# Optimization experiments

Measured on AMD Instinct MI355X. Metric: run time of the kernel, lower is better.

Reference implementation:

```python
"""Hybrid diffusion / flow-matching backbone layer (Hymba-style parallel head groups).

One trunk layer (DEPTH layers in general) over latent tokens with a context prefix
sharing the same layer weights. The mixing width is split into two head groups fed by
ONE combined input projection and merged by concatenation into ONE output projection:
  group A: multi-head latent attention (low-rank compressed q and kv, decoupled
           rotary key using 2-D axial rotary positions on the latent grid),
  group B: FNet Fourier mixing (real part of a 2-D DFT over positions x group channels)
           followed by a linear map.
Each group output is multiplied by a SiLU gate path of its own width (Mamba-block style).
adaLN modulation (shift, scale, gate) from SiLU(c) for latents and SiLU(c_ctx) for context;
post-normalisation with DeepNorm residual scaling.

Inputs:  x (BATCH, SEQ, D_MODEL), c (BATCH, D_MODEL), ctx (BATCH, CTX_LEN, D_MODEL),
         c_ctx (D_MODEL,), per-layer weights stacked over a leading DEPTH axis.
Output:  latent stream (BATCH, SEQ, D_MODEL).
"""
import math
import jax, jax.numpy as jnp
from jax import lax
import numpy as np

D_MODEL = 1024
BATCH = 16
SEQ = 4096
DEPTH = 1

CTX_LEN = 256
GRID_W = 64
MLA_HEADS = 8
NOPE_DIM = 64
ROPE_DIM = 32
V_DIM = 64
QK_DIM = NOPE_DIM + ROPE_DIM
Q_LORA = 256
KV_LORA = 128
MLA_WIDTH = MLA_HEADS * V_DIM
F_GROUPS = 4
F_GROUP_DIM = 128
F_WIDTH = F_GROUPS * F_GROUP_DIM
D_MIX = MLA_WIDTH + F_WIDTH
IN_SPLITS = (Q_LORA, KV_LORA, ROPE_DIM, MLA_WIDTH, F_WIDTH, F_WIDTH)
D_IN = sum(IN_SPLITS)
ROPE_BASE = 10000.0
Q_BLOCK = 128
LN_EPS = 1e-6
DEEPNORM_ALPHA = (2.0 * DEPTH) ** 0.25
DEEPNORM_BETA = (8.0 * DEPTH) ** -0.25


def _layer_norm(x, g=None, b=None):
    xf = x.astype(jnp.float32)
    mu = jnp.mean(xf, axis=-1, keepdims=True)
    var = jnp.mean(jnp.square(xf - mu), axis=-1, keepdims=True)
    y = (xf - mu) * lax.rsqrt(var + LN_EPS)
    if g is not None:
        y = y * g.astype(jnp.float32) + b.astype(jnp.float32)
    return y.astype(x.dtype)


def _rms_norm(x, g):
    xf = x.astype(jnp.float32)
    y = xf * lax.rsqrt(jnp.mean(jnp.square(xf), axis=-1, keepdims=True) + LN_EPS)
    return (y * g.astype(jnp.float32)).astype(x.dtype)


def _modulation(cvec, w_ada, b_ada):
    m = jax.nn.silu(cvec) @ w_ada + b_ada
    return jnp.split(m, 3, axis=-1)


def _axial_rope_tables(n_tokens, dtype):
    n_rows = n_tokens // GRID_W
    rows, cols = jnp.meshgrid(jnp.arange(n_rows), jnp.arange(GRID_W), indexing="ij")
    rows = rows.reshape(-1).astype(jnp.float32)
    cols = cols.reshape(-1).astype(jnp.float32)
    axis_dim = ROPE_DIM // 2
    inv_freq = ROPE_BASE ** (-jnp.arange(0, axis_dim, 2, dtype=jnp.float32) / axis_dim)
    ang = jnp.concatenate([rows[:, None] * inv_freq, cols[:, None] * inv_freq], axis=-1)
    ang = jnp.concatenate([ang, ang], axis=-1)
    return jnp.cos(ang).astype(dtype), jnp.sin(ang).astype(dtype)


def _apply_rope(x, cos, sin):
    half = x.shape[-1] // 2
    rot = jnp.concatenate([-x[..., half:], x[..., :half]], axis=-1)
    return x * cos + rot * sin


def _split_proj(h, w_in, b_in):
    proj = h @ w_in + b_in
    idx = [int(v) for v in np.cumsum(IN_SPLITS)[:-1]]
    return jnp.split(proj, idx, axis=-1)


def _mla_q(q_lat, q_norm_g, w_q_up):
    b, t, _ = q_lat.shape
    q = (_rms_norm(q_lat, q_norm_g) @ w_q_up).reshape(b, t, MLA_HEADS, QK_DIM)
    return q[..., :NOPE_DIM], q[..., NOPE_DIM:]


def _mla_kv(c_kv, kv_norm_g, w_kv_up):
    b, t, _ = c_kv.shape
    kv = (_rms_norm(c_kv, kv_norm_g) @ w_kv_up).reshape(b, t, MLA_HEADS, NOPE_DIM + V_DIM)
    return kv[..., :NOPE_DIM], kv[..., NOPE_DIM:]


def _assemble_k(k_nope, k_rope):
    b, t, h, _ = k_nope.shape
    return jnp.concatenate([k_nope, jnp.broadcast_to(k_rope[:, :, None, :], (b, t, h, ROPE_DIM))], axis=-1)


def _softmax_attend(q, k, v):
    s = jnp.einsum("bqhd,bkhd->bhqk", q, k).astype(jnp.float32) * (1.0 / math.sqrt(QK_DIM))
    p = jax.nn.softmax(s, axis=-1).astype(v.dtype)
    return jnp.einsum("bhqk,bkhv->bqhv", p, v)


def _latent_attention(q, k_lat, v_lat, k_ctx, v_ctx):
    b, s, h, d = q.shape
    k = jnp.concatenate([k_ctx, k_lat], axis=1)
    v = jnp.concatenate([v_ctx, v_lat], axis=1)
    qb = q.reshape(b, s // Q_BLOCK, Q_BLOCK, h, d).transpose(1, 0, 2, 3, 4)
    o = lax.map(lambda qi: _softmax_attend(qi, k, v), qb)
    return o.transpose(1, 0, 2, 3, 4).reshape(b, s, h * V_DIM)


def _fourier_mix(u, w_fourier, b_fourier):
    b, t, _ = u.shape
    ug = u.reshape(b, t, F_GROUPS, F_GROUP_DIM).astype(jnp.float32)
    z = jnp.fft.fft2(ug, axes=(1, 3), norm="ortho").real.astype(u.dtype).reshape(b, t, F_WIDTH)
    return z @ w_fourier + b_fourier


def _merge_out(attn, four, g_mla, g_f, w_out, b_out):
    y = jnp.concatenate([attn * jax.nn.silu(g_mla), four * jax.nn.silu(g_f)], axis=-1)
    return y @ w_out + b_out


def setup_inputs(seed: int = 0) -> dict:
    key = jax.random.key(seed)
    ks = jax.random.split(key, 20)
    f32 = jnp.float32
    nrm = lambda k, shape, s: jax.random.normal(k, shape, f32) * s
    return {
        "x": nrm(ks[0], (BATCH, SEQ, D_MODEL), 1.0),
        "c": nrm(ks[1], (BATCH, D_MODEL), 1.0),
        "ctx": nrm(ks[2], (BATCH, CTX_LEN, D_MODEL), 1.0),
        "c_ctx": nrm(ks[3], (D_MODEL,), 1.0),
        "w_ada": nrm(ks[4], (DEPTH, D_MODEL, 3 * D_MODEL), 0.5 * D_MODEL ** -0.5),
        "b_ada": nrm(ks[5], (DEPTH, 3 * D_MODEL), 0.02),
        "w_in": nrm(ks[6], (DEPTH, D_MODEL, D_IN), D_MODEL ** -0.5),
        "b_in": nrm(ks[7], (DEPTH, D_IN), 0.02),
        "q_norm_g": 1.0 + nrm(ks[8], (DEPTH, Q_LORA), 0.02),
        "w_q_up": nrm(ks[9], (DEPTH, Q_LORA, MLA_HEADS * QK_DIM), Q_LORA ** -0.5),
        "kv_norm_g": 1.0 + nrm(ks[10], (DEPTH, KV_LORA), 0.02),
        "w_kv_up": nrm(ks[11], (DEPTH, KV_LORA, MLA_HEADS * (NOPE_DIM + V_DIM)), KV_LORA ** -0.5),
        "w_fourier": nrm(ks[12], (DEPTH, F_WIDTH, F_WIDTH), F_WIDTH ** -0.5),
        "b_fourier": nrm(ks[13], (DEPTH, F_WIDTH), 0.02),
        "w_out": nrm(ks[14], (DEPTH, D_MIX, D_MODEL), DEEPNORM_BETA * D_MIX ** -0.5),
        "b_out": nrm(ks[15], (DEPTH, D_MODEL), 0.02),
        "post_ln_g": 1.0 + nrm(ks[16], (DEPTH, D_MODEL), 0.02),
        "post_ln_b": nrm(ks[17], (DEPTH, D_MODEL), 0.02),
    }


def reference(x, c, ctx, c_ctx, w_ada, b_ada, w_in, b_in, q_norm_g, w_q_up, kv_norm_g,
              w_kv_up, w_fourier, b_fourier, w_out, b_out, post_ln_g, post_ln_b):
    seq = x.shape[1]
    cos, sin = _axial_rope_tables(seq, x.dtype)
    cos_q, sin_q = cos[None, :, None, :], sin[None, :, None, :]
    cos_k, sin_k = cos[None], sin[None]
    for l in range(DEPTH):
        shift_x, scale_x, gate_x = _modulation(c, w_ada[l], b_ada[l])
        shift_c, scale_c, gate_c = _modulation(c_ctx, w_ada[l], b_ada[l])

        h_c = _layer_norm(ctx) * (1.0 + scale_c) + shift_c
        qlat_c, ckv_c, krope_c, gmla_c, fin_c, gf_c = _split_proj(h_c, w_in[l], b_in[l])
        knope_c, v_c = _mla_kv(ckv_c, kv_norm_g[l], w_kv_up[l])
        k_c = _assemble_k(knope_c, krope_c)

        h_x = _layer_norm(x) * (1.0 + scale_x[:, None, :]) + shift_x[:, None, :]
        qlat_x, ckv_x, krope_x, gmla_x, fin_x, gf_x = _split_proj(h_x, w_in[l], b_in[l])
        qnope_x, qrope_x = _mla_q(qlat_x, q_norm_g[l], w_q_up[l])
        q_x = jnp.concatenate([qnope_x, _apply_rope(qrope_x, cos_q, sin_q)], axis=-1)
        knope_x, v_x = _mla_kv(ckv_x, kv_norm_g[l], w_kv_up[l])
        k_x = _assemble_k(knope_x, _apply_rope(krope_x, cos_k, sin_k))
        attn_x = _latent_attention(q_x, k_x, v_x, k_c, v_c)
        four_x = _fourier_mix(fin_x, w_fourier[l], b_fourier[l])
        y_x = _merge_out(attn_x, four_x, gmla_x, gf_x, w_out[l], b_out[l])
        x_new = _layer_norm(DEEPNORM_ALPHA * x + gate_x[:, None, :] * y_x, post_ln_g[l], post_ln_b[l])

        if l + 1 < DEPTH:
            qnope_c, qrope_c = _mla_q(qlat_c, q_norm_g[l], w_q_up[l])
            q_c = jnp.concatenate([qnope_c, qrope_c], axis=-1)
            b, t, _ = ctx.shape
            attn_c = _softmax_attend(q_c, k_c, v_c).reshape(b, t, MLA_WIDTH)
            four_c = _fourier_mix(fin_c, w_fourier[l], b_fourier[l])
            y_c = _merge_out(attn_c, four_c, gmla_c, gf_c, w_out[l], b_out[l])
            ctx = _layer_norm(DEEPNORM_ALPHA * ctx + gate_c * y_c, post_ln_g[l], post_ln_b[l])
        x = x_new
    return x
```

## Files before the change

### kernel.hip

```cpp
#include <hip/hip_runtime.h>
#include <hip/hip_cooperative_groups.h>
#include <cstdio>
#include <cstdint>
namespace cg = cooperative_groups;

#define LAS __attribute__((address_space(3)))
typedef unsigned short bf16_t;
typedef short bf16x8 __attribute__((ext_vector_type(8)));
typedef short s16x4 __attribute__((ext_vector_type(4)));
typedef float f32x4 __attribute__((ext_vector_type(4)));
typedef float f32x16 __attribute__((ext_vector_type(16)));
typedef unsigned u32x4 __attribute__((ext_vector_type(4)));
typedef float f32x2_t __attribute__((ext_vector_type(2)));
typedef __bf16 bf16x2_t __attribute__((ext_vector_type(2)));

constexpr int NTHR = 512;
constexpr int LDS_BYTES = 147456;
constexpr int DM = 1024, BATCH = 16, SEQ = 4096, CTX = 256, NLAT = BATCH * SEQ  , NCTX = BATCH * CTX  , NROW = NLAT + NCTX  ;
constexpr int SKV = CTX + SEQ;
constexpr int NH = 8, DQK = 96, DV = 64, QW = NH * DQK  , VW = NH * DV  ;
constexpr float LN_EPS = 1e-6f;
constexpr float ALPHA = 1.189207115002721f;
constexpr float C2 = 1.4426950408889634f * 0.10206207261596577f;
constexpr float FNORM = 0.0013810679320049757f;
// ... 186 lines not shown
    for (int e = 0; e < 4; ++e) {
        const float p0 = __shfl_xor(v0[e], 32), p1 = __shfl_xor(v1[e], 32);
        v0[e] = v0[e] * c0[e] + sg * p0 * s0[e];
        v1[e] = v1[e] * c1[e] + sg * p1 * s1[e];
    }
}
__device__ __forceinline__ int krow_of(int row) {
    if (row < NLAT) return (row >> 12) * SKV + CTX + (row & 4095);
    const int r = row - NLAT; return (r >> 8) * SKV + (r & 255);
}
__device__ __forceinline__ float ssq8(const f32x4& v0, const f32x4& v1) { return (v0[0] * v0[0] + v0[1] * v0[1]) + (v0[2] * v0[2] + v0[3] * v0[3]) + (v1[0] * v1[0] + v1[1] * v1[1]) + (v1[2] * v1[2] + v1[3] * v1[3]); }

struct EpiIn {
    static constexpr bool PERM = true;
    unsigned char* ws;
    __device__ __forceinline__ void operator()(AccRef acc, const Unit& u, int wr, int wc, int fr, int fq) const {
        const int pn = u.pn, row0 = u.pm * 256 + wr * 64 + fr, colt = wc * 32 + 8 * fq;
        f32x4 bv[2][2];
#pragma unroll
        for (int bj = 0; bj < 2; ++bj)
#pragma unroll
            for (int n = 0; n < 2; ++n) bv[bj][n] = wsat<f32x4>(ws, (unsigned)WS_BIN2 + (unsigned)(pn * 256 + bj * 128 + colt + 4 * n) * 4u);
        if (pn == 0) {
#pragma unroll
            for (int ai = 0; ai < 2; ++ai)
#pragma unroll
                for (int m = 0; m < 4; ++m) { const int row = row0 + ai * 128 + m * 16; float ss = 0.f;
#pragma unroll
                    for (int bj = 0; bj < 2; ++bj) { const f32x4 v0 = acc[ai][bj][m][0] + bv[bj][0], v1 = acc[ai][bj][m][1] + bv[bj][1];
                        ss += ssq8(v0, v1);
                        wsat<u32x4>(ws, (unsigned)WS_QLAT + (unsigned)(row * 256 + bj * 128 + colt) * 2u) = pack8(v0, v1); }
                    ss += __shfl_xor(ss, 16); ss += __shfl_xor(ss, 32);
                    if (fq == 0) wsat<float>(ws, (unsigned)WS_QSS + (unsigned)(row * 4 + wc) * 4u) = ss; }
        } else if (pn == 1) {
#pragma unroll
            for (int ai = 0; ai < 2; ++ai)
#pragma unroll
                for (int m = 0; m < 4; ++m) { const int row = row0 + ai * 128 + m * 16;
                    { const f32x4 v0 = acc[ai][0][m][0] + bv[0][0], v1 = acc[ai][0][m][1] + bv[0][1];
                      float ss = ssq8(v0, v1);
                      wsat<u32x4>(ws, (unsigned)WS_CKV + (unsigned)(row * 128 + colt) * 2u) = pack8(v0, v1);
                      ss += __shfl_xor(ss, 16); ss += __shfl_xor(ss, 32);
                      if (fq == 0) wsat<float>(ws, (unsigned)WS_KSS + (unsigned)(row * 4 + wc) * 4u) = ss; }
                    if (wc == 0) {
                        f32x4 v0 = acc[ai][1][m][0] + bv[1][0], v1 = acc[ai][1][m][1] + bv[1][1];
                        if (u.pm < 256) rope8(v0, v1, row & 4095, fq, ws);
                        const u32x4 w = pack8(v0, v1); const unsigned ko = (unsigned)WS_K + (unsigned)(krow_of(row) * QW + 64 + 8 * fq) * 2u;
#pragma unroll
                        for (int h = 0; h < NH; ++h) wsat<u32x4>(ws, ko + (unsigned)(h * DQK * 2)) = w;
                    } }
        } else {
            const int kind = (pn - 2) >> 1, cbase = ((pn - 2) & 1) * 256 + colt;
            const unsigned dbase = (unsigned)WS_SGM + (unsigned)kind * (unsigned)(WS_FIN - WS_SGM);
#pragma unroll
            for (int ai = 0; ai < 2; ++ai)
#pragma unroll
                for (int m = 0; m < 4; ++m) { const int row = row0 + ai * 128 + m * 16;
#pragma unroll
                    for (int bj = 0; bj < 2; ++bj) { f32x4 v0 = acc[ai][bj][m][0] + bv[bj][0], v1 = acc[ai][bj][m][1] + bv[bj][1];
                        if (kind != 1) { v0 = silu4(v0); v1 = silu4(v1); }
                        wsat<u32x4>(ws, dbase + (unsigned)(row * 512 + cbase + bj * 128) * 2u) = pack8(v0, v1); } }
        }
    }
};
struct EpiQ {
    static constexpr bool PERM = true;
    unsigned char* ws;
    __device__ __forceinline__ void operator()(AccRef acc, const Unit& u, int wr, int wc, int fr, int fq) const {
        const int pn = u.pn, row0 = u.pm * 256 + wr * 64 + fr, colt = wc * 32 + 8 * fq;
#pragma unroll
        for (int ai = 0; ai < 2; ++ai)
#pragma unroll
            for (int m = 0; m < 4; ++m) { const int row = row0 + ai * 128 + m * 16;
                const f32x4 q4 = wsat<f32x4>(ws, (unsigned)WS_QSS + (unsigned)row * 16u);
                const float rs = __builtin_amdgcn_rsqf(((q4[0] + q4[1]) + (q4[2] + q4[3])) * (1.f / 256.f) + LN_EPS) * C2;
#pragma unroll
                for (int bj = 0; bj < 2; ++bj) { f32x4 v0 = acc[ai][bj][m][0] * rs, v1 = acc[ai][bj][m][1] * rs;
                    if (pn < 2) { const int c = pn * 256 + bj * 128 + colt; wsat<u32x4>(ws, (unsigned)WS_Q + (unsigned)(row * QW + (c >> 6) * DQK + (c & 63)) * 2u) = pack8(v0, v1); }
                    else { rope8(v0, v1, row & 4095, fq, ws); wsat<u32x4>(ws, (unsigned)WS_Q + (unsigned)(row * QW + (4 * bj + wc) * DQK + 64 + 8 * fq) * 2u) = pack8(v0, v1); } } }
    }
};
struct EpiKV {
    static constexpr bool PERM = true;
    unsigned char* ws;
    __device__ __forceinline__ void operator()(AccRef acc, const Unit& u, int wr, int wc, int fr, int fq) const {
        const int pn = u.pn, row0 = u.pm * 256 + wr * 64 + fr, colt = wc * 32 + 8 * fq;
#pragma unroll
        for (int ai = 0; ai < 2; ++ai)
#pragma unroll
            for (int m = 0; m < 4; ++m) { const int row = row0 + ai * 128 + m * 16; const int kr = krow_of(row);
                const f32x4 q4 = wsat<f32x4>(ws, (unsigned)WS_KSS + (unsigned)row * 16u);
                const float rs = __builtin_amdgcn_rsqf(((q4[0] + q4[1]) + (q4[2] + q4[3])) * (1.f / 128.f) + LN_EPS);
#pragma unroll
                for (int bj = 0; bj < 2; ++bj) { const f32x4 v0 = acc[ai][bj][m][0] * rs, v1 = acc[ai][bj][m][1] * rs;
                    if (pn < 2) { const int c = pn * 256 + bj * 128 + colt; wsat<u32x4>(ws, (unsigned)WS_K + (unsigned)(kr * QW + (c >> 6) * DQK + (c & 63)) * 2u) = pack8(v0, v1); }
                    else { const int c = (pn - 2) * 256 + bj * 128 + colt; wsat<u32x4>(ws, (unsigned)WS_V + (unsigned)(kr * VW + c) * 2u) = pack8(v0, v1); } } }
    }
};
struct EpiF0 {
    static constexpr bool PERM = true;
    unsigned char* ws;
    __device__ __forceinline__ void operator()(AccRef acc, const Unit& u, int wr, int wc, int fr, int fq) const {
        const int bg = u.pn >> 4, bgrp = u.pn & 15;
        const unsigned base = (unsigned)WS_X + ((unsigned)((bg * 128 + wr * 64 + fr) * 64 + 4 * bgrp + (wc >> 1)) * 128u + 32u * (wc & 1) + 8u * fq) * 2u;
#pragma unroll
        for (int ai = 0; ai < 2; ++ai)
#pragma unroll
            for (int m = 0; m < 4; ++m)
#pragma unroll
                for (int bj = 0; bj < 2; ++bj)
                    wsat<u32x4>(ws, base + (unsigned)(((m * 16 * 64 + 2 * bj) * 128 + ai * 64) * 2)) = pack8(acc[ai][bj][m][0], acc[ai][bj][m][1]);
    }
};
struct EpiF1 {
    static constexpr bool PERM = true;
    unsigned char* ws;
    __device__ __forceinline__ void operator()(AccRef acc, const Unit& u, int wr, int wc, int fr, int fq) const {
        if (wr != 0) return;
        const int bg = u.pn >> 5, mq = u.pn & 31;
        const int b0 = 32 * (wc & 1) + 8 * fq;
        const unsigned base = (unsigned)WS_Y2 + ((unsigned)(((bg * 64 + fr) * 128 + 4 * mq + (wc >> 1)) * 2) * 64u + (unsigned)b0) * 2u;
        unsigned tbase = (unsigned)(fr * 64 + b0) * 4u; asm volatile("" : "+v"(tbase));
#pragma unroll
        for (int m = 0; m < 4; ++m)
#pragma unroll
            for (int n = 0; n < 2; ++n) {
                const unsigned to = tbase + (unsigned)((m * 16 * 64 + 4 * n) * 4);
                const f32x4 c = wsat<f32x4>(ws, (unsigned)WS_TWC + to), sn = wsat<f32x4>(ws, (unsigned)WS_TWS + to);
#pragma unroll
                for (int bj = 0; bj < 2; ++bj) {
                    const f32x4 re = acc[0][bj][m][n], im = acc[1][bj][m][n]; const f32x4 orr = re * c + im * sn, oi = im * c - re * sn;
                    const unsigned off = base + (unsigned)(((m * 16 * 128 + 2 * bj) * 2 * 64 + 4 * n) * 2);
                    uint2 w0, w1; w0.x = cvtpk(orr[0], orr[1]); w0.y = cvtpk(orr[2], orr[3]); w1.x = cvtpk(oi[0], oi[1]); w1.y = cvtpk(oi[2], oi[3]);
                    wsat<uint2>(ws, off) = w0; wsat<uint2>(ws, off + 128u) = w1; }
                asm volatile("" ::: "memory");
            }
    }
};
struct EpiF2 {
    static constexpr bool PERM = true;
    unsigned char* ws;
    __device__ __forceinline__ void operator()(AccRef acc, const Unit& u, int wr, int wc, int fr, int fq) const {
        if (wr != 0) return;
        const int bg = u.pn >> 5, dq = u.pn & 31, batch = bg >> 2, g = bg & 3;
#pragma unroll
        for (int m = 0; m < 4; ++m) { const int c = m * 16 + fr;
#pragma unroll
            for (int bj = 0; bj < 2; ++bj) { const int d = 2 * dq + bj, mcol0 = 32 * wc + 8 * fq;
                wsat<u32x4>(ws, (unsigned)WS_Z + (unsigned)((batch * 4096 + 64 * c + d) * 512 + 128 * g + mcol0) * 2u) = pack8(acc[0][bj][m][0], acc[0][bj][m][1]); } }
    }
};
struct EpiF3 {
    static constexpr bool PERM = true;
    unsigned char* ws; const float* bias;
    __device__ __forceinline__ void operator()(AccRef acc, const Unit& u, int wr, int wc, int fr, int fq) const {
        const int row0 = u.pm * 256 + wr * 64 + fr, col0 = u.pn * 256 + wc * 32 + 8 * fq;
        f32x4 bv[2][2];
#pragma unroll
        for (int bj = 0; bj < 2; ++bj)
#pragma unroll
            for (int n = 0; n < 2; ++n) bv[bj][n] = *(const f32x4*)(bias + col0 + bj * 128 + 4 * n);
#pragma unroll
        for (int ai = 0; ai < 2; ++ai)
#pragma unroll
            for (int m = 0; m < 4; ++m) { const int row = row0 + ai * 128 + m * 16;
#pragma unroll
                for (int bj = 0; bj < 2; ++bj) { const int c = col0 + bj * 128; const u32x4 gq = wsat<u32x4>(ws, (unsigned)WS_SGF + (unsigned)(row * 512 + c) * 2u);
                    f32x4 v0 = acc[ai][bj][m][0] + bv[bj][0], v1 = acc[ai][bj][m][1] + bv[bj][1];
                    v0 = v0 * (f32x4){bf_lo(gq.x), bf_hi(gq.x), bf_lo(gq.y), bf_hi(gq.y)}; v1 = v1 * (f32x4){bf_lo(gq.z), bf_hi(gq.z), bf_lo(gq.w), bf_hi(gq.w)};
                    wsat<u32x4>(ws, (unsigned)WS_YMIX + (unsigned)(row * 1024 + 512 + c) * 2u) = pack8(v0, v1); } }
    }
};
struct EpiOut {
    static constexpr bool PERM = false;
    unsigned char* ws; const float* bias; const float* x; float* R;
    __device__ __forceinline__ void operator()(AccRef acc, const Unit& u, int wr, int wc, int fr, int fq) const {
        const int row0 = u.pm * 256 + wr * 64 + fr, col0 = u.pn * 256 + wc * 32 + 4 * fq;
        const unsigned gate = (unsigned)WS_MOD + (unsigned)((u.pm >> 4) * 3072 + 2048 + col0) * 4u;
        f32x4 bv[2][2], gv[2][2];
#pragma unroll
        for (int bj = 0; bj < 2; ++bj)
#pragma unroll
            for (int n = 0; n < 2; ++n) { bv[bj][n] = *(const f32x4*)(bias + col0 + bj * 128 + 16 * n); gv[bj][n] = wsat<f32x4>(ws, gate + (unsigned)(bj * 128 + 16 * n) * 4u); }
#pragma unroll
        for (int ai = 0; ai < 2; ++ai)
#pragma unroll
            for (int m = 0; m < 4; ++m) { const unsigned off = (unsigned)((row0 + ai * 128 + m * 16) * 1024 + col0) * 4u;
#pragma unroll
                for (int bj = 0; bj < 2; ++bj)
#pragma unroll
                    for (int n = 0; n < 2; ++n) { const unsigned o2 = off + (unsigned)(bj * 128 + 16 * n) * 4u; const f32x4 xv = *(const f32x4*)((const unsigned char*)x + (size_t)o2);
                        *(f32x4*)((unsigned char*)R + (size_t)o2) = xv * ALPHA + gv[bj][n] * (acc[ai][bj][m][n] + bv[bj][n]); } }
    }
};

namespace att {
constexpr int KBYTES = 12288, VBYTES = 8192, BUF = KBYTES + VBYTES;
constexpr int LDS_WS = 2 * BUF, LDS_OST = LDS_WS + 8 * 256, LDS_TOTAL = LDS_OST + 8 * 4096;
constexpr int NT = SKV / 64;
__device__ __forceinline__ int crow(int r, int hi) { return (r & 3) + 8 * (r >> 2) + 4 * hi; }
__device__ __forceinline__ void attn_unit(int b, int h, int qb, const bf16_t* Q, const bf16_t* K, const bf16_t* V, const bf16_t* SGM, bf16_t* YMIX, LAS unsigned char* lds) {
    int tid_ = threadIdx.x; asm volatile("" : "+v"(tid_));
    const int tid = tid_, lane = tid & 63, r32 = lane & 31, hi = lane >> 5; const int wid = __builtin_amdgcn_readfirstlane(tid >> 6);
    const size_t krow0 = (size_t)b * SKV; const int qrow0 = b * SEQ + qb * 256 + wid * 32;
    const int kch = tid >> 6, kkey = tid & 63;
    const bf16_t* gK0 = K + (krow0 + kkey) * QW + h * DQK + kch * 8;
    const bf16_t* gK1 = gK0 + 64;
    const bf16_t* gV = V + (krow0 + ((tid >> 2) & 63)) * VW + h * DV + (tid >> 8) * 32 + (tid & 3) * 8;
    u32x4 rk0, rk1 = (u32x4){0, 0, 0, 0}, rv;
#define ATT_LOAD(t) do { rk0 = *(const u32x4*)(gK0 + (size_t)(t) * 64 * QW); if (tid < 256) rk1 = *(const u32x4*)(gK1 + (size_t)(t) * 64 * QW); rv = *(const u32x4*)(gV + (size_t)(t) * 64 * VW); } while (0)
#define ATT_WRITE(bo) do { *(LAS u32x4*)(lds + (bo) + tid * 16) = rk0; if (tid < 256) *(LAS u32x4*)(lds + (bo) + 8192 + tid * 16) = rk1; *(LAS u32x4*)(lds + (bo) + KBYTES + tid * 16) = rv; } while (0)
    ATT_LOAD(0);
    bf16x8 qr[6];
#pragma unroll
    for (int d0 = 0; d0 < 6; ++d0) qr[d0] = *(const bf16x8*)(Q + (size_t)(qrow0 + r32) * QW + h * DQK + d0 * 16 + hi * 8);
    LAS float* wsf = (LAS float*)(lds + LDS_WS) + wid * 64;
    float mrun = -1e30f, lrun = 0.f; f32x16 o[2]; o[0] = f32x16{}; o[1] = f32x16{};
    ATT_WRITE(0);
    __syncthreads();
    for (int t = 0; t < NT; ++t) {
        const int bo = (t & 1) * BUF;
        if (t + 1 < NT) ATT_LOAD(t + 1);
        f32x16 p0 = f32x16{}, p1 = f32x16{};
        { const LAS unsigned char* kp = lds + bo + hi * 1024 + r32 * 16;
#pragma unroll
          for (int d0 = 0; d0 < 6; ++d0) { const bf16x8 b0 = *(const LAS bf16x8*)(kp + d0 * 2048), b1 = *(const LAS bf16x8*)(kp + d0 * 2048 + 512);
              p0 = __builtin_amdgcn_mfma_f32_32x32x16_bf16(b0, qr[d0], p0, 0, 0, 0); p1 = __builtin_amdgcn_mfma_f32_32x32x16_bf16(b1, qr[d0], p1, 0, 0, 0); } }
        float rm = fmaxf(p0[0], p1[0]);
#pragma unroll
        for (int r = 1; r < 16; ++r) rm = fmaxf(rm, fmaxf(p0[r], p1[r]));
        rm = fmaxf(rm, __shfl_xor(rm, 32));
        if (!__all(rm <= mrun)) {
            const float mn = fmaxf(mrun, rm), al = __builtin_amdgcn_exp2f(mrun - mn); mrun = mn; lrun *= al;
            if (hi == 0) wsf[r32] = al;
            asm volatile("s_waitcnt lgkmcnt(0)" ::: "memory");
#pragma unroll
            for (int d_ = 0; d_ < 2; ++d_)
#pragma unroll
                for (int r = 0; r < 16; ++r) o[d_][r] *= wsf[crow(r, hi)];
        }
        float sacc = 0.f;
#pragma unroll
        for (int r = 0; r < 16; ++r) { p0[r] = __builtin_amdgcn_exp2f(p0[r] - mrun); p1[r] = __builtin_amdgcn_exp2f(p1[r] - mrun); sacc += p0[r] + p1[r]; }
        lrun += sacc;
        u32x4 pw[4];
#pragma unroll
        for (int i = 0; i < 4; ++i) { pw[0][i] = cvtpk(p0[2 * i], p0[2 * i + 1]); pw[1][i] = cvtpk(p0[8 + 2 * i], p0[9 + 2 * i]); pw[2][i] = cvtpk(p1[2 * i], p1[2 * i + 1]); pw[3][i] = cvtpk(p1[8 + 2 * i], p1[9 + 2 * i]); }
        { const int vb = (int)(unsigned)(uintptr_t)(lds + bo + KBYTES) + ((lane >> 4) & 1) * 32 + (lane & 3) * 8 + (4 * hi + ((lane & 15) >> 2)) * 64;
#pragma unroll
          for (int d0 = 0; d0 < 2; ++d0) { s16x4 lo[4], hh[4];
#pragma unroll
              for (int ks = 0; ks < 4; ++ks) {
                  asm volatile("ds_read_b64_tr_b16 %0,%1 offset:%c2" : "=&v"(lo[ks]) : "v"(vb), "i"(d0 * 4096 + ks * 1024) : "memory");
                  asm volatile("ds_read_b64_tr_b16 %0,%1 offset:%c2" : "=&v"(hh[ks]) : "v"(vb), "i"(d0 * 4096 + ks * 1024 + 512) : "memory"); }
              asm volatile("s_waitcnt lgkmcnt(0)" ::: "memory"); __builtin_amdgcn_sched_barrier(0);
#pragma unroll
              for (int ks = 0; ks < 4; ++ks) { const bf16x8 vf = (bf16x8){lo[ks][0], lo[ks][1], lo[ks][2], lo[ks][3], hh[ks][0], hh[ks][1], hh[ks][2], hh[ks][3]};
                  o[d0] = __builtin_amdgcn_mfma_f32_32x32x16_bf16(__builtin_bit_cast(bf16x8, pw[ks]), vf, o[d0], 0, 0, 0); } } }
        if (t + 1 < NT) ATT_WRITE(((t + 1) & 1) * BUF);
        __syncthreads();
    }
#undef ATT_LOAD
#undef ATT_WRITE
    lrun += __shfl_xor(lrun, 32);
    if (hi == 0) wsf[32 + r32] = lrun;
    asm volatile("s_waitcnt lgkmcnt(0)" ::: "memory");
    LAS bf16_t* stg = (LAS bf16_t*)(lds + LDS_OST) + wid * 2048;
#pragma unroll
    for (int r = 0; r < 16; ++r) { const int orow = crow(r, hi); const float rl = __builtin_amdgcn_rcpf(wsf[32 + orow]);
#pragma unroll
        for (int d0 = 0; d0 < 2; ++d0) stg[orow * 64 + d0 * 32 + r32] = (bf16_t)(cvtpk(o[d0][r] * rl, 0.f) & 0xffffu); }
    asm volatile("s_waitcnt lgkmcnt(0)" ::: "memory");
#pragma unroll
    for (int i = 0; i < 4; ++i) { const int row = i * 8 + (lane >> 3), ch = lane & 7; const u32x4 v = *(const LAS u32x4*)(stg + row * 64 + ch * 8);
        const size_t grow = (size_t)(qrow0 + row);
        const u32x4 g = *(const u32x4*)(SGM + grow * 512 + h * DV + ch * 8);
        u32x4 w; w.x = cvtpk(bf_lo(v.x) * bf_lo(g.x), bf_hi(v.x) * bf_hi(g.x)); w.y = cvtpk(bf_lo(v.y) * bf_lo(g.y), bf_hi(v.y) * bf_hi(g.y));
        w.z = cvtpk(bf_lo(v.z) * bf_lo(g.z), bf_hi(v.z) * bf_hi(g.z)); w.w = cvtpk(bf_lo(v.w) * bf_lo(g.w), bf_hi(v.w) * bf_hi(g.w));
        *(u32x4*)(YMIX + grow * 1024 + h * DV + ch * 8) = w; }
    __syncthreads();
}
}

__device__ __forceinline__ float cos_rev(double rev) { rev -= floor(rev); return __builtin_amdgcn_cosf((float)rev); }
__device__ __forceinline__ float sin_rev(double rev) { rev -= floor(rev); return __builtin_amdgcn_sinf((float)rev); }
__device__ __forceinline__ void transpose_item(const float* W, int K, int N, bf16_t* WT, int k0, int n0, int drow0, const float* kscale, LAS float* scr, int lane) {
#pragma unroll 8
    for (int i = 0; i < 32; ++i) { const int kk = 2 * i + (lane >> 5); float v = W[(size_t)(k0 + kk) * N + n0 + (lane & 31)]; if (kscale) v *= kscale[k0 + kk]; scr[kk * 33 + (lane & 31)] = v; }
    asm volatile("s_waitcnt lgkmcnt(0)" ::: "memory");
    const int c = lane & 7;
#pragma unroll
    for (int j = 0; j < 4; ++j) { const int n = (lane >> 3) + 8 * j; const LAS float* s = scr + (8 * c) * 33 + n;
        u32x4 o; o.x = cvtpk(s[0 * 33], s[1 * 33]); o.y = cvtpk(s[2 * 33], s[3 * 33]); o.z = cvtpk(s[4 * 33], s[5 * 33]); o.w = cvtpk(s[6 * 33], s[7 * 33]);
        *(u32x4*)(WT + (size_t)(drow0 + n) * K + k0 + 8 * c) = o; }
    asm volatile("s_waitcnt lgkmcnt(0)" ::: "memory");
}
__device__ __forceinline__ int win_drow(int j) {
    if (j < 416) return j;
    if (j < 928) return 512 + (j - 416);
    if (j < 1440) return 1024 + (j - 928);
    return 1536 + (j - 1440);
}

#ifndef PH_MASK
#define PH_MASK 0xFFFF
#endif
#define PH(k) ((PH_MASK >> (k)) & 1)
struct Args { const float* in[18]; float* out; unsigned char* ws; };

__global__ void __launch_bounds__(NTHR, 2) mk_fwd(Args a) {
    extern __shared__ __attribute__((aligned(16))) unsigned char lds_raw[];
    LAS unsigned char* lds = (LAS unsigned char*)lds_raw;
    cg::grid_group grid = cg::this_grid();
    const int tid = threadIdx.x, lane = tid & 63, wave = __builtin_amdgcn_readfirstlane(tid >> 6);
    const int G = gridDim.x, bx = blockIdx.x;
    const int vcu = (G % 8 == 0) ? (bx % 8) * (G / 8) + bx / 8 : bx;
    const int gw = bx * 8 + wave, NGW = G * 8;
#define KARGS() ([]() __attribute__((always_inline)) { const __attribute__((address_space(4))) Args* p_ = (const __attribute__((address_space(4))) Args*)__builtin_amdgcn_kernarg_segment_ptr(); asm volatile("" : "+s"(p_)); return p_; }())
#define WS() ((unsigned char*)KARGS()->ws)
#define INP(i) ((const float*)KARGS()->in[i])
    if (PH(0)) {
    unsigned char* ws = WS();
    if (bx < 192) {
        const float *cvec = INP(1), *c_ctx = INP(3), *w_ada = INP(4), *b_ada = INP(5);
        float* MOD = (float*)(ws + WS_MOD);
        LAS float* S = (LAS float*)lds;
        LAS float* red = S + 17 * 1024;
        for (int i = tid; i < 17 * 1024; i += NTHR) { const float v = i < 16 * 1024 ? cvec[i] : c_ctx[i - 16 * 1024]; S[i] = v / (1.f + __expf(-v)); }
        __syncthreads();
        const int col = tid & 15, ks = tid >> 4, col0 = bx * 16;
        float acc[17];
#pragma unroll
        for (int r = 0; r < 17; ++r) acc[r] = 0.f;
        for (int k = ks; k < 1024; k += 32) { const float w = w_ada[(size_t)k * 3072 + col0 + col];
#pragma unroll
            for (int r = 0; r < 17; ++r) acc[r] += S[r * 1024 + k] * w; }
#pragma unroll
        for (int r = 0; r < 17; ++r) red[(ks * 17 + r) * 16 + col] = acc[r];
        __syncthreads();
        if (tid < 272) { const int r = tid >> 4, cc = tid & 15; float s = 0.f;
            for (int k2 = 0; k2 < 32; ++k2) s += red[(k2 * 17 + r) * 16 + cc];
            MOD[r * 3072 + col0 + cc] = s + b_ada[col0 + cc]; }
        __syncthreads();
    }
    {
        LAS float* scr = (LAS float*)(lds + wave * 16384);
        constexpr int I_IN = 16 * 61, I_Q = 4 * 24, I_KV = 2 * 32, I_F = 8 * 16, I_O = 16 * 32, NITEMS = I_IN + I_Q + I_KV + I_F + I_O;
        for (int it = gw; it < NITEMS; it += NGW) {
            int r = it;
            if (r < I_IN) { const int kb = r / 61, nb = r % 61; transpose_item(INP(6), 1024, 1952, (bf16_t*)(ws + WS_WIN), 64 * kb, 32 * nb, win_drow(32 * nb), nullptr, scr, lane); continue; } r -= I_IN;
            if (r < I_Q) { const int kb = r / 24, nb = r % 24, hh = nb / 3, part = nb % 3; const int dr = part < 2 ? hh * 64 + part * 32 : 512 + hh * 32;
                transpose_item(INP(9), 256, 768, (bf16_t*)(ws + WS_WQ), 64 * kb, 32 * nb, dr, INP(8), scr, lane); continue; } r -= I_Q;
            if (r < I_KV) { const int kb = r / 32, nb = r % 32, hh = nb / 4, part = nb % 4; const int dr = part < 2 ? hh * 64 + part * 32 : 512 + hh * 64 + (part - 2) * 32;
                transpose_item(INP(11), 128, 1024, (bf16_t*)(ws + WS_WKV), 64 * kb, 32 * nb, dr, INP(10), scr, lane); continue; } r -= I_KV;
            if (r < I_F) { const int kb = r / 16, nb = r % 16; transpose_item(INP(12), 512, 512, (bf16_t*)(ws + WS_WF), 64 * kb, 32 * nb, 32 * nb, nullptr, scr, lane); continue; } r -= I_F;
            { const int kb = r / 32, nb = r % 32; transpose_item(INP(14), 1024, 1024, (bf16_t*)(ws + WS_WO), 64 * kb, 32 * nb, 32 * nb, nullptr, scr, lane); }
        }
    }
    {
        float* ropeC = (float*)(ws + WS_ROPEC); float* ropeS = (float*)(ws + WS_ROPES);
        float* TWC = (float*)(ws + WS_TWC); float* TWS = (float*)(ws + WS_TWS); float* BIN2 = (float*)(ws + WS_BIN2);
        bf16_t *FcT = (bf16_t*)(ws + WS_FC), *G1 = (bf16_t*)(ws + WS_G1), *G2 = (bf16_t*)(ws + WS_G2), *WinT = (bf16_t*)(ws + WS_WIN);
        const float* b_in = INP(7);
        const int gt = bx * NTHR + tid, NT_ = G * NTHR;
        const double INV2PI = 0.15915494309189535;
        for (int i = gt; i < 4096 * 16; i += NT_) { const int pos = i >> 4, aa = i & 15; const int comp = aa < 8 ? (pos >> 6) : (pos & 63); const int fi = aa & 7;
            const double invf = fi == 0 ? 1.0 : fi == 1 ? 0.31622776601683794 : fi == 2 ? 0.1 : fi == 3 ? 0.031622776601683794 : fi == 4 ? 0.01 : fi == 5 ? 0.0031622776601683794 : fi == 6 ? 0.001 : 0.00031622776601683794;
            const double rev = (double)comp * invf * INV2PI; ropeC[i] = cos_rev(rev); ropeS[i] = sin_rev(rev); }
        for (int i = gt; i < 4096; i += NT_) { const int d = i >> 6, b = i & 63; const double rev = (double)((b * d) & 4095) / 4096.0; TWC[i] = cos_rev(rev); TWS[i] = sin_rev(rev); }
        for (int i = gt; i < 256 * 128; i += NT_) { const int r = i >> 7, kk = i & 127;
            { const int part = r >> 7, mc = r & 127; const double rev = (double)((kk * mc) & 127) / 128.0; const float v = part == 0 ? cos_rev(rev) : -sin_rev(rev); FcT[i] = (bf16_t)(cvtpk(v, 0.f) & 0xffffu); }
            { const int ai = r >> 7, q = r & 127, part = kk >> 6, aa = kk & 63; float v = 0.f;
              if (q < 64) { const double rev = (double)((aa * q) & 63) / 64.0; v = ai == 0 ? (part == 0 ? cos_rev(rev) : sin_rev(rev)) : (part == 0 ? -sin_rev(rev) : cos_rev(rev)); }
              G1[i] = (bf16_t)(cvtpk(v, 0.f) & 0xffffu); }
            { const int part = kk >> 6, bb = kk & 63; float v = 0.f;
              if (r < 64) { const double rev = (double)((bb * r) & 63) / 64.0; v = (part == 0 ? cos_rev(rev) : sin_rev(rev)) * FNORM; }
              G2[i] = (bf16_t)(cvtpk(v, 0.f) & 0xffffu); } }
        for (int i = gt; i < 2048; i += NT_) { float v = 0.f;
            if (i < 416) v = b_in[i]; else if (i >= 512 && i < 1024) v = b_in[416 + (i - 512)]; else if (i >= 1024 && i < 1536) v = b_in[928 + (i - 1024)]; else if (i >= 1536) v = b_in[1440 + (i - 1536)];
            BIN2[i] = v; }
        for (int i = gt; i < 96 * 1024 / 8; i += NT_) *(u32x4*)(WinT + (size_t)416 * 1024 + (size_t)i * 8) = (u32x4){0, 0, 0, 0};
    }
    }
    grid.sync();

    if (PH(1)) {
    unsigned char* ws = WS(); const float *x = INP(0), *ctx = INP(2);
    const float* MOD = (const float*)(ws + WS_MOD); bf16_t* XN = (bf16_t*)(ws + WS_XN);
    for (int m = gw; m < NROW; m += NGW) {
        const float* src = m < NLAT ? x + (size_t)m * DM : ctx + (size_t)(m - NLAT) * DM;
        const float* mod = MOD + (size_t)(m < NLAT ? (m >> 12) : 16) * 3072;
        const f32x4* xr = (const f32x4*)src + lane;
        f32x4 v[4]; float s = 0.f;
#pragma unroll
        for (int j = 0; j < 4; ++j) { v[j] = xr[64 * j]; s += (v[j][0] + v[j][1]) + (v[j][2] + v[j][3]); }
        const float mean = wave_sum(s) * (1.f / DM); float s2 = 0.f;
#pragma unroll
        for (int j = 0; j < 4; ++j) { v[j] = v[j] - mean; s2 += (v[j][0] * v[j][0] + v[j][1] * v[j][1]) + (v[j][2] * v[j][2] + v[j][3] * v[j][3]); }
        const float rstd = 1.f / sqrtf(wave_sum(s2) * (1.f / DM) + LN_EPS);
        uint2* o8 = (uint2*)(XN + (size_t)m * DM) + lane;
#pragma unroll
        for (int j = 0; j < 4; ++j) { const f32x4 sh = ((const f32x4*)mod)[lane + 64 * j], sc = ((const f32x4*)(mod + 1024))[lane + 64 * j];
            const f32x4 hv = v[j] * rstd * (sc + 1.f) + sh; uint2 w; w.x = cvtpk(hv[0], hv[1]); w.y = cvtpk(hv[2], hv[3]); o8[64 * j] = w; }
    }
    }
    grid.sync();

    if (PH(2)) {
        unsigned char* ws = WS();
        pg8::ProbRM P{(const bf16_t*)(ws + WS_XN), (const bf16_t*)(ws + WS_WIN), 1024, 1024, 16};
        pg8::GridOrder S; S.init(256, 8, G, bx, 16, 1);
        EpiIn E{ws};
        pg8::gemm_phase(lds, P, S, E);
    }
    grid.sync();

    if (PH(3)) {
        unsigned char* ws = WS();
        pg8::ProbRM P{(const bf16_t*)(ws + WS_QLAT), (const bf16_t*)(ws + WS_WQ), 256, 256, 4}; pg8::GridOrder S; S.init(256, 3, G, bx);
        EpiQ E{ws};
        pg8::gemm_phase(lds, P, S, E);
    }
    if (PH(4)) {
        unsigned char* ws = WS();
        pg8::ProbRM P{(const bf16_t*)(ws + WS_CKV), (const bf16_t*)(ws + WS_WKV), 128, 128, 2}; pg8::GridOrder S; S.init(272, 4, G, bx);
        EpiKV E{ws};
        pg8::gemm_phase(lds, P, S, E);
    }
    if (PH(5)) {
        unsigned char* ws = WS();
        pg8::ProbF0 P{(const bf16_t*)(ws + WS_FC), (const bf16_t*)(ws + WS_FIN), 2}; pg8::LinOrder S; S.init(1024, G, bx);
        EpiF0 E{ws};
        pg8::gemm_phase(lds, P, S, E);
    }
    grid.sync();

    if (PH(6)) {
        unsigned char* ws = WS();
        pg8::ProbRM P{(const bf16_t*)(ws + WS_G1), (const bf16_t*)(ws + WS_X), 128, 128, 2}; pg8::LinOrder S; S.init(2048, G, bx);
        EpiF1 E{ws};
        pg8::gemm_phase(lds, P, S, E);
    }
    grid.sync();

    if (PH(7)) {
        unsigned char* ws = WS();
        pg8::ProbRM P{(const bf16_t*)(ws + WS_G2), (const bf16_t*)(ws + WS_Y2), 128, 128, 2}; pg8::LinOrder S; S.init(2048, G, bx);
        EpiF2 E{ws};
        pg8::gemm_phase(lds, P, S, E);
    }
    grid.sync();

#ifndef NO_ATT
    if (PH(8)) {
    unsigned char* ws = WS();
    for (int i = 0;; ++i) { const int L = i * G + vcu; if (L >= 2048) break; const int bh = L >> 4, qb = L & 15;
        att::attn_unit(bh >> 3, bh & 7, qb, (const bf16_t*)(ws + WS_Q), (const bf16_t*)(ws + WS_K), (const bf16_t*)(ws + WS_V), (const bf16_t*)(ws + WS_SGM), (bf16_t*)(ws + WS_YMIX), lds); }
    }
#else
    { bf16_t* YMIX = (bf16_t*)(WS() + WS_YMIX);
    for (int m = gw; m < NLAT; m += NGW) *(u32x4*)(YMIX + (size_t)m * 1024 + lane * 8) = (u32x4){0, 0, 0, 0}; }
#endif
    if (PH(9)) {
        unsigned char* ws = WS();
        pg8::ProbRM P{(const bf16_t*)(ws + WS_Z), (const bf16_t*)(ws + WS_WF), 512, 512, 8}; pg8::GridOrder S; S.init(256, 2, G, bx);
        EpiF3 E{ws, INP(13)};
        pg8::gemm_phase(lds, P, S, E);
    }
    grid.sync();

    if (PH(10)) {
        unsigned char* ws = WS();
        pg8::ProbRM P{(const bf16_t*)(ws + WS_YMIX), (const bf16_t*)(ws + WS_WO), 1024, 1024, 16}; pg8::GridOrder S; S.init(256, 4, G, bx);
        EpiOut E{ws, INP(15), INP(0), (float*)KARGS()->out};
        pg8::gemm_phase(lds, P, S, E);
    }
    grid.sync();

    if (PH(11)) {
    float* outp = (float*)KARGS()->out; const float *post_g = INP(16), *post_b = INP(17);
    for (int m = gw; m < NLAT; m += NGW) {
        f32x4* xr = (f32x4*)(outp + (size_t)m * DM) + lane;
        f32x4 v[4]; float s = 0.f;
#pragma unroll
        for (int j = 0; j < 4; ++j) { v[j] = xr[64 * j]; s += (v[j][0] + v[j][1]) + (v[j][2] + v[j][3]); }
        const float mean = wave_sum(s) * (1.f / DM); float s2 = 0.f;
#pragma unroll
        for (int j = 0; j < 4; ++j) { v[j] = v[j] - mean; s2 += (v[j][0] * v[j][0] + v[j][1] * v[j][1]) + (v[j][2] * v[j][2] + v[j][3] * v[j][3]); }
        const float rstd = 1.f / sqrtf(wave_sum(s2) * (1.f / DM) + LN_EPS);
#pragma unroll
        for (int j = 0; j < 4; ++j) { const f32x4 gg = ((const f32x4*)post_g)[lane + 64 * j], b4 = ((const f32x4*)post_b)[lane + 64 * j]; xr[64 * j] = v[j] * rstd * gg + b4; }
    }
    }
}

extern "C" void kernel_launch(void* const* d_in, const int* in_sizes, int n_in, void* d_out, int out_size, void* d_ws, size_t ws_size, hipStream_t stream) {
    static int grid = 0;
    if (grid == 0) {
        if (n_in != 18 || out_size != NLAT * DM || ws_size < WS_END) { fprintf(stderr, "kernel_launch: unexpected shapes: n_in %d out %d ws %zu (need %zu)\n", n_in, out_size, ws_size, (size_t)WS_END); grid = -1; return; }
        int dev = 0, cus = 0, per_cu = 0;
        (void)hipGetDevice(&dev);
        (void)hipDeviceGetAttribute(&cus, hipDeviceAttributeMultiprocessorCount, dev);
        (void)hipFuncSetAttribute((const void*)mk_fwd, hipFuncAttributeMaxDynamicSharedMemorySize, LDS_BYTES);
        (void)hipOccupancyMaxActiveBlocksPerMultiprocessor(&per_cu, (const void*)mk_fwd, NTHR, LDS_BYTES);
        if (per_cu < 1) { fprintf(stderr, "kernel_launch: occupancy query reports %d blocks/CU\n", per_cu); grid = -1; return; }
        grid = cus;
    }
    if (grid < 0) return;
    Args a{};
    for (int i = 0; i < 18; ++i) a.in[i] = (const float*)d_in[i];
    a.out = (float*)d_out; a.ws = (unsigned char*)d_ws;
    void* args[] = {&a};
    hipError_t e = hipLaunchCooperativeKernel((const void*)mk_fwd, dim3(grid), dim3(NTHR), args, LDS_BYTES, stream);
    if (e != hipSuccess) fprintf(stderr, "cooperative launch failed: %s (grid %d)\n", hipGetErrorString(e), grid);
}
```

Measured before the change: 2.424 ms.

## Replace cooperative grid.sync with hierarchical per-XCD atomic barrier

Swaps each cooperative-groups grid.sync for a two-level barrier. Blocks first arrive on a counter for their own XCD (read from the hardware register); the last arriver on each XCD then joins a top-level counter across XCDs. The aim is to cut the cross-die atomic traffic and latency of the seven grid-wide syncs. It adds a memset of the first 64KB of workspace on every launch, a spin timeout fallback, and a risk that the barrier counters overlap workspace regions used for other data.

```diff
diff --git a/kernel.hip b/kernel.hip
--- a/kernel.hip
+++ b/kernel.hip
@@ -512,6 +512,68 @@
     return 1536 + (j - 1440);
 }
 
+
+#define XB_TMO      128
+#define XB_XCNT(j)  (256  + 64 * (j))
+#define XB_XSUB(j)  (1280 + 64 * (j))
+#define XB_XGEN(j)  (2304 + 64 * (j))
+#define XB_TOP      3328
+#define XB_TOPGEN   3392
+#define XCD_BAR_WORDS 3456
+#define XB_SPIN_CAP (1u << 18)
+__device__ __forceinline__ unsigned xb_ld(unsigned* p)              { return __hip_atomic_load(p, __ATOMIC_RELAXED, __HIP_MEMORY_SCOPE_AGENT); }
+__device__ __forceinline__ unsigned xb_add(unsigned* p, unsigned v) { return __hip_atomic_fetch_add(p, v, __ATOMIC_RELAXED, __HIP_MEMORY_SCOPE_AGENT); }
+__device__ __forceinline__ unsigned xb_xcc_id() { return (unsigned)__builtin_amdgcn_s_getreg((3 << 11) | 20) & 0xFu; }
+#define XB_SPIN(cond, bar) do { unsigned _sp = 0; while (cond) { __builtin_amdgcn_s_sleep(1); \
+    if ((++_sp & 255u) == 0u) { if (xb_ld(&(bar)[XB_TMO])) break; if (_sp > XB_SPIN_CAP) { atomicAdd(&(bar)[XB_TMO], 1u); break; } } } } while (0)
+struct XcdBarrier { unsigned* bar; unsigned x; volatile LAS unsigned* st; };
+__device__ __forceinline__ XcdBarrier xcd_barrier_post(unsigned* bar, volatile LAS unsigned* st) {
+    XcdBarrier b; b.bar = bar; b.x = xb_xcc_id(); b.st = st;
+    if (threadIdx.x == 0) (void)xb_add(&bar[XB_XCNT(b.x)], 1u);
+    return b;
+}
+__device__ __forceinline__ void xcd_barrier_complete(unsigned* bar, unsigned x, unsigned& nloc, unsigned& nx) {
+    const unsigned G = gridDim.x * gridDim.y * gridDim.z;
+    unsigned sum, cnt, mine, sp = 0u;
+    for (;;) {
+        sum = 0u; cnt = 0u; mine = 0u;
+#pragma unroll
+        for (unsigned j = 0; j < 16; ++j) { const unsigned c = xb_ld(&bar[XB_XCNT(j)]); sum += c; cnt += (c > 0u) ? 1u : 0u; mine = (j == x) ? c : mine; }
+        if (sum == G) break;
+        __builtin_amdgcn_s_sleep(1);
+        if ((++sp & 255u) == 0u) { if (xb_ld(&bar[XB_TMO])) break; if (sp > XB_SPIN_CAP) { atomicAdd(&bar[XB_TMO], 1u); break; } }
+    }
+    nloc = mine > 0u ? mine : 1u; nx = cnt > 0u ? cnt : 1u;
+}
+__device__ __forceinline__ void xcd_barrier(const XcdBarrier& b) {
+    asm volatile("s_waitcnt vmcnt(0)" ::: "memory");
+    __syncthreads();
+    if (threadIdx.x == 0) {
+        unsigned* bar = b.bar;
+        __builtin_amdgcn_s_waitcnt(0);
+        unsigned nloc = b.st[0], nx = b.st[1];
+        if (nloc == 0u) { xcd_barrier_complete(bar, b.x, nloc, nx); b.st[0] = nloc; b.st[1] = nx; }
+        const unsigned old = xb_add(&bar[XB_XSUB(b.x)], 1u);
+        const unsigned gen = old / nloc;
+        if (old + 1u == (gen + 1u) * nloc) {
+            __builtin_amdgcn_fence(__ATOMIC_RELEASE, "agent");
+            asm volatile("s_waitcnt vmcnt(0)" ::: "memory");
+            const unsigned og = xb_add(&bar[XB_TOP], 1u);
+            const unsigned tg = og / nx;
+            if (og + 1u == (tg + 1u) * nx) xb_add(&bar[XB_TOPGEN], 1u);
+            else XB_SPIN(xb_ld(&bar[XB_TOPGEN]) == tg, bar);
+            __builtin_amdgcn_fence(__ATOMIC_ACQUIRE, "agent");
+            xb_add(&bar[XB_XGEN(b.x)], 1u);
+            asm volatile("s_waitcnt vmcnt(0)" ::: "memory");
+        } else {
+            XB_SPIN(xb_ld(&bar[XB_XGEN(b.x)]) == gen, bar);
+            __builtin_amdgcn_fence(__ATOMIC_ACQUIRE, "agent");
+            asm volatile("s_waitcnt vmcnt(0)" ::: "memory");
+        }
+    }
+    __syncthreads();
+}
+
 #ifndef PH_MASK
 #define PH_MASK 0xFFFF
 #endif
@@ -526,9 +588,14 @@
     const int G = gridDim.x, bx = blockIdx.x;
     const int vcu = (G % 8 == 0) ? (bx % 8) * (G / 8) + bx / 8 : bx;
     const int gw = bx * 8 + wave, NGW = G * 8;
+    volatile LAS unsigned* MISC = (volatile LAS unsigned*)(lds + 131072 + 320);
+    if (tid < 32) MISC[tid] = 0u;
+    __syncthreads();
 #define KARGS() ([]() __attribute__((always_inline)) { const __attribute__((address_space(4))) Args* p_ = (const __attribute__((address_space(4))) Args*)__builtin_amdgcn_kernarg_segment_ptr(); asm volatile("" : "+s"(p_)); return p_; }())
 #define WS() ((unsigned char*)KARGS()->ws)
 #define INP(i) ((const float*)KARGS()->in[i])
+    const XcdBarrier xbar = xcd_barrier_post((unsigned*)WS(), MISC + 8);
+#define GRID_BAR() xcd_barrier(xbar)
     if (PH(0)) {
     unsigned char* ws = WS();
     if (bx < 192) {
@@ -614,7 +681,7 @@
             const f32x4 hv = v[j] * rstd * (sc + 1.f) + sh; uint2 w; w.x = cvtpk(hv[0], hv[1]); w.y = cvtpk(hv[2], hv[3]); o8[64 * j] = w; }
     }
     }
-    grid.sync();
+    GRID_BAR();
 
     if (PH(2)) {
         unsigned char* ws = WS();
@@ -623,7 +690,7 @@
         EpiIn E{ws};
         pg8::gemm_phase(lds, P, S, E);
     }
-    grid.sync();
+    GRID_BAR();
 
     if (PH(3)) {
         unsigned char* ws = WS();
@@ -643,7 +710,7 @@
         EpiF0 E{ws};
         pg8::gemm_phase(lds, P, S, E);
     }
-    grid.sync();
+    GRID_BAR();
 
     if (PH(6)) {
         unsigned char* ws = WS();
@@ -651,7 +718,7 @@
         EpiF1 E{ws};
         pg8::gemm_phase(lds, P, S, E);
     }
-    grid.sync();
+    GRID_BAR();
 
     if (PH(7)) {
         unsigned char* ws = WS();
@@ -659,7 +726,7 @@
         EpiF2 E{ws};
         pg8::gemm_phase(lds, P, S, E);
     }
-    grid.sync();
+    GRID_BAR();
 
 #ifndef NO_ATT
     if (PH(8)) {
@@ -677,7 +744,7 @@
         EpiF3 E{ws, INP(13)};
         pg8::gemm_phase(lds, P, S, E);
     }
-    grid.sync();
+    GRID_BAR();
 
     if (PH(10)) {
         unsigned char* ws = WS();
@@ -685,7 +752,7 @@
         EpiOut E{ws, INP(15), INP(0), (float*)KARGS()->out};
         pg8::gemm_phase(lds, P, S, E);
     }
-    grid.sync();
+    GRID_BAR();
 
     if (PH(11)) {
     float* outp = (float*)KARGS()->out; const float *post_g = INP(16), *post_b = INP(17);
@@ -717,6 +784,7 @@
         grid = cus;
     }
     if (grid < 0) return;
+    (void)hipMemsetAsync(d_ws, 0, 65536, stream);
     Args a{};
     for (int i = 0; i < 18; ++i) a.in[i] = (const float*)d_in[i];
     a.out = (float*)d_out; a.ws = (unsigned char*)d_ws;
```

New measurement: 2.293 ms. 1.06x faster.
